# Optimization experiments

Hardware: AMD Instinct MI355X
Metric: run time of the kernel (lower is better)

## Reference

```python
"""Hybrid streaming encoder: one inference step of DEPTH layers for two request groups sharing weights.

Per layer (sandwich RMSNorm: pre-norm in, post-norm on the sub-layer output that is added):
  x += 0.5 * post(SwiGLU_1(pre(x)))                      macaron first half-step
  h = pre(x); p = h @ w_in                               single combined projection whose columns are
      partitioned into gMLP u|v, pooling input, HGRN2 q|f|i|out-gate and 3 per-channel branch gates
  A: chunked gMLP spatial gating, 128-aligned chunks, lower-triangular 128x128 mix per head group
  B: multi-scale trailing mean pooling (windows 2/4/8/16 per channel group) minus token,
     per-group linear map, per-channel scale
  C: HGRN2 gated linear recurrence with 128x128 state per head, exact chunkwise form
  merged = sum_b sigmoid(gate_b) * (o_b @ w_branch_b);   x += post(merged @ w_out)
  x += 0.5 * post(SwiGLU_2(pre(x)))                      macaron second half-step

Inputs: x_prompt (BATCH, SEQ, D_MODEL), x_sample (DEC_BATCH, DEC_SEQ, D_MODEL),
  state_pool (DEPTH, DEC_BATCH, POOL_BUF, B_WIDTH): last 15 pooling-input rows per layer,
  state_hgrn (DEPTH, DEC_BATCH, C_HEADS, C_HEAD_K, C_HEAD_V): HGRN2 recurrent state per layer,
  then the weights (leading DEPTH axis).
Returns the tuple
  (y_prompt      (BATCH, SEQ, D_MODEL),
   y_sample      (DEC_BATCH, DEC_SEQ, D_MODEL),
   pool_prompt   (DEPTH, BATCH, POOL_BUF, B_WIDTH),
   pool_sample   (DEPTH, DEC_BATCH, POOL_BUF, B_WIDTH),
   hgrn_prompt   (DEPTH, BATCH, C_HEADS, C_HEAD_K, C_HEAD_V),
   hgrn_sample   (DEPTH, DEC_BATCH, C_HEADS, C_HEAD_K, C_HEAD_V),
   gmlp_v_sample (DEPTH, DEC_BATCH, DEC_SEQ, A_WIDTH))
"""
import jax, jax.numpy as jnp
from jax import lax

D_MODEL = 1024
BATCH = 2
SEQ = 16384
DEPTH = 4
DEC_BATCH = 8
DEC_SEQ = 64

CHUNK = 64
D_FF = 2816
A_HEADS = 4
A_HEAD = 128
A_WIDTH = A_HEADS * A_HEAD
GMLP_CHUNK = 128
B_GROUPS = 4
B_GROUP = 128
B_WIDTH = B_GROUPS * B_GROUP
POOL_WINDOWS = (2, 4, 8, 16)
POOL_BUF = 15
C_HEADS = 4
C_HEAD_K = 128
C_HEAD_V = 128
C_WIDTH = C_HEADS * C_HEAD_V
HGRN_BLOCK = CHUNK

N_BRANCH = 3
MIX_WIDTH = A_WIDTH + B_WIDTH + C_WIDTH
IN_COLS = 2 * A_WIDTH + B_WIDTH + 4 * C_WIDTH + N_BRANCH * D_MODEL
SPLIT_POINTS = (A_WIDTH, 2 * A_WIDTH, 2 * A_WIDTH + B_WIDTH,
                2 * A_WIDTH + B_WIDTH + C_WIDTH, 2 * A_WIDTH + B_WIDTH + 2 * C_WIDTH,
                2 * A_WIDTH + B_WIDTH + 3 * C_WIDTH, 2 * A_WIDTH + B_WIDTH + 4 * C_WIDTH)
EPS = 1e-6
F_FLOOR = 1e-30


def rms_norm(x, g):
    xf = x.astype(jnp.float32)
    y = xf * lax.rsqrt(jnp.mean(xf * xf, axis=-1, keepdims=True) + EPS)
    return (y * g.astype(jnp.float32)).astype(x.dtype)


def swiglu(x, w_gu, w_down):
    g, u = jnp.split(x @ w_gu, 2, axis=-1)
    return (jax.nn.silu(g) * u) @ w_down


def chunk_gmlp(u, v, w_s, b_s):
    bsz, t, _ = v.shape
    L = min(t, GMLP_CHUNK)
    n = t // L
    vb = v.reshape(bsz, n, L, A_HEADS, A_HEAD)
    w = jnp.tril(w_s[:, :L, :L])
    mixed = jnp.einsum('hts,bnshc->bnthc', w, vb) + b_s[:, :L].T[:, :, None]
    return u * mixed.reshape(bsz, t, A_WIDTH)


def multi_scale_pool(xb, prev, n_prev_valid, w_pool, scale):
    bsz, t, _ = xb.shape
    xp = jnp.concatenate([prev.astype(xb.dtype), xb], axis=1)
    cs = jnp.pad(jnp.cumsum(xp.astype(jnp.float32), axis=1), ((0, 0), (1, 0), (0, 0)))
    avail = jnp.arange(t) + 1 + n_prev_valid
    outs = []
    for g, w in enumerate(POOL_WINDOWS):
        sl = slice(g * B_GROUP, (g + 1) * B_GROUP)
        s = cs[:, POOL_BUF + 1:POOL_BUF + 1 + t, sl] - cs[:, POOL_BUF + 1 - w:POOL_BUF + 1 - w + t, sl]
        cnt = jnp.minimum(avail, w).astype(jnp.float32)
        outs.append(s / cnt[None, :, None] - xb[:, :, sl].astype(jnp.float32))
    pooled = jnp.stack(outs, axis=2)
    y = jnp.einsum('btgc,gcd->btgd', pooled, w_pool.astype(jnp.float32)).reshape(bsz, t, B_WIDTH)
    y = y * scale.astype(jnp.float32)
    return y.astype(xb.dtype), xp[:, -POOL_BUF:]


def hgrn_block(S0, q, k, v, logf):
    L = q.shape[1]
    b = jnp.cumsum(logf, axis=1)
    o_inter = jnp.einsum('blhk,bhkv->blhv', q * jnp.exp(b), S0)
    causal = jnp.tril(jnp.ones((L, L), dtype=bool))[None, :, :, None, None]
    diff = b[:, :, None] - b[:, None, :]
    decay = jnp.where(causal, jnp.exp(jnp.where(causal, diff, 0.0)), 0.0)
    scores = jnp.einsum('bthk,bshk,btshk->bhts', q, k, decay)
    o = o_inter + jnp.einsum('bhts,bshv->bthv', scores, v)
    b_last = b[:, -1]
    S = jnp.exp(b_last)[..., None] * S0 + jnp.einsum('bshk,bshv->bhkv', k * jnp.exp(b_last[:, None] - b), v)
    return S, o


def hgrn2(xq, xf, xi, xg, lb, S0, out_gain):
    bsz, t, _ = xq.shape
    f32 = jnp.float32
    q = jax.nn.silu(xq.astype(f32)) * (C_HEAD_K ** -0.5)
    z = xf.astype(f32)
    lb = lb.astype(f32)
    f = lb + (1.0 - lb) * jax.nn.sigmoid(z)
    logf = jnp.log(jnp.maximum(f, F_FLOOR))
    k = (1.0 - lb) * jax.nn.sigmoid(-z)
    v = xi.astype(f32)
    L = min(t, HGRN_BLOCK)
    n = t // L

    def to_blocks(a, d):
        return a.reshape(bsz, n, L, C_HEADS, d).transpose(1, 0, 2, 3, 4)

    S, o = lax.scan(lambda s, xs: hgrn_block(s, *xs), S0.astype(f32),
                    (to_blocks(q, C_HEAD_K), to_blocks(k, C_HEAD_K), to_blocks(v, C_HEAD_V), to_blocks(logf, C_HEAD_K)))
    o = o.transpose(1, 0, 2, 3, 4).reshape(bsz, t, C_HEADS, C_HEAD_V)
    o = rms_norm(o, out_gain) * jax.nn.silu(xg.astype(f32).reshape(bsz, t, C_HEADS, C_HEAD_V))
    return o.reshape(bsz, t, C_WIDTH).astype(xq.dtype), S


def trunk_layer(x, pool_prev, pool_valid, s_prev, lb, gains, w1_gu, w1_dn, w_in, v_gain, w_s, b_s,
                w_pool, pool_scale, c_gain, w_branch, w_out, w2_gu, w2_dn):
    bsz, t, _ = x.shape
    x = x + 0.5 * rms_norm(swiglu(rms_norm(x, gains[0]), w1_gu, w1_dn), gains[1])
    h = rms_norm(x, gains[2])
    xu, xv, xb, xq, xf, xi, xg, gates = jnp.split(h @ w_in, SPLIT_POINTS, axis=-1)
    u = jax.nn.gelu(xu)
    v = rms_norm(jax.nn.gelu(xv), v_gain)
    o_a = chunk_gmlp(u, v, w_s, b_s)
    o_b, pool_new = multi_scale_pool(xb, pool_prev, pool_valid, w_pool, pool_scale)
    o_c, s_new = hgrn2(xq, xf, xi, xg, lb, s_prev, c_gain)
    y_a = o_a @ w_branch[:A_WIDTH]
    y_b = o_b @ w_branch[A_WIDTH:A_WIDTH + B_WIDTH]
    y_c = o_c @ w_branch[A_WIDTH + B_WIDTH:]
    g = jax.nn.sigmoid(gates.astype(jnp.float32)).astype(x.dtype).reshape(bsz, t, N_BRANCH, D_MODEL)
    merged = g[:, :, 0] * y_a + g[:, :, 1] * y_b + g[:, :, 2] * y_c
    x = x + rms_norm(merged @ w_out, gains[3])
    x = x + 0.5 * rms_norm(swiglu(rms_norm(x, gains[4]), w2_gu, w2_dn), gains[5])
    return x, pool_new, s_new, v


def setup_inputs(seed: int = 0) -> dict:
    key = jax.random.key(seed)
    ks = jax.random.split(key, 20)

    def nrm(k, shape, scale):
        return jax.random.normal(k, shape, jnp.float32) * scale

    return {
        'x_prompt': nrm(ks[0], (BATCH, SEQ, D_MODEL), 1.0),
        'x_sample': nrm(ks[1], (DEC_BATCH, DEC_SEQ, D_MODEL), 1.0),
        'state_pool': nrm(ks[2], (DEPTH, DEC_BATCH, POOL_BUF, B_WIDTH), 1.0),
        'state_hgrn': nrm(ks[3], (DEPTH, DEC_BATCH, C_HEADS, C_HEAD_K, C_HEAD_V), 0.5),
        'norm_gains': 1.0 + nrm(ks[4], (DEPTH, 6, D_MODEL), 0.02),
        'w_ffn1_gu': nrm(ks[5], (DEPTH, D_MODEL, 2 * D_FF), D_MODEL ** -0.5),
        'w_ffn1_down': nrm(ks[6], (DEPTH, D_FF, D_MODEL), D_FF ** -0.5),
        'w_in': nrm(ks[7], (DEPTH, D_MODEL, IN_COLS), D_MODEL ** -0.5),
        'gmlp_v_gain': 1.0 + nrm(ks[8], (DEPTH, A_WIDTH), 0.02),
        'gmlp_w_s': nrm(ks[9], (DEPTH, A_HEADS, GMLP_CHUNK, GMLP_CHUNK), GMLP_CHUNK ** -0.5),
        'gmlp_b_s': 1.0 + nrm(ks[10], (DEPTH, A_HEADS, GMLP_CHUNK), 0.02),
        'pool_w': nrm(ks[11], (DEPTH, B_GROUPS, B_GROUP, B_GROUP), B_GROUP ** -0.5),
        'pool_scale': 1.0 + nrm(ks[12], (DEPTH, B_WIDTH), 0.1),
        'hgrn_lower_bounds': nrm(ks[13], (DEPTH, C_WIDTH), 0.5),
        'hgrn_out_gain': 1.0 + nrm(ks[14], (DEPTH, C_HEAD_V), 0.02),
        'w_branch': nrm(ks[15], (DEPTH, MIX_WIDTH, D_MODEL), A_WIDTH ** -0.5),
        'w_out': nrm(ks[16], (DEPTH, D_MODEL, D_MODEL), D_MODEL ** -0.5),
        'w_ffn2_gu': nrm(ks[17], (DEPTH, D_MODEL, 2 * D_FF), D_MODEL ** -0.5),
        'w_ffn2_down': nrm(ks[18], (DEPTH, D_FF, D_MODEL), D_FF ** -0.5),
    }


def reference(x_prompt, x_sample, state_pool, state_hgrn, norm_gains, w_ffn1_gu, w_ffn1_down, w_in,
              gmlp_v_gain, gmlp_w_s, gmlp_b_s, pool_w, pool_scale, hgrn_lower_bounds, hgrn_out_gain,
              w_branch, w_out, w_ffn2_gu, w_ffn2_down):
    lb_soft = jax.nn.softmax(hgrn_lower_bounds.astype(jnp.float32), axis=0)
    lb_all = jnp.cumsum(lb_soft, axis=0) - lb_soft[0]
    bp = x_prompt.shape[0]
    zero_pool = jnp.zeros((bp, POOL_BUF, B_WIDTH), x_prompt.dtype)
    zero_state = jnp.zeros((bp, C_HEADS, C_HEAD_K, C_HEAD_V), jnp.float32)
    xp, xs = x_prompt, x_sample
    pool_p, pool_s, hg_p, hg_s, v_s = [], [], [], [], []
    for l in range(DEPTH):
        weights = (lb_all[l], norm_gains[l], w_ffn1_gu[l], w_ffn1_down[l], w_in[l], gmlp_v_gain[l],
                   gmlp_w_s[l], gmlp_b_s[l], pool_w[l], pool_scale[l], hgrn_out_gain[l], w_branch[l],
                   w_out[l], w_ffn2_gu[l], w_ffn2_down[l])
        xp, pp, sp, _ = trunk_layer(xp, zero_pool, 0, zero_state, *weights)
        xs, ps, ss, vs = trunk_layer(xs, state_pool[l], POOL_BUF, state_hgrn[l], *weights)
        pool_p.append(pp)
        pool_s.append(ps)
        hg_p.append(sp.astype(state_hgrn.dtype))
        hg_s.append(ss.astype(state_hgrn.dtype))
        v_s.append(vs)
    pool_prompt = jnp.stack(pool_p, axis=0)
    pool_sample = jnp.stack(pool_s, axis=0)
    hgrn_prompt = jnp.stack(hg_p, axis=0)
    hgrn_sample = jnp.stack(hg_s, axis=0)
    gmlp_v_sample = jnp.stack(v_s, axis=0)
    return (xp, xs, pool_prompt, pool_sample, hgrn_prompt, hgrn_sample, gmlp_v_sample)
```

## Files before the change

kernel.hip:

```cpp
#include <hip/hip_runtime.h>
#include <hip/hip_cooperative_groups.h>
#include <cstdio>
namespace cg = cooperative_groups;

#define LAS __attribute__((address_space(3)))
typedef unsigned short u16;
typedef short bf16x8 __attribute__((ext_vector_type(8)));
typedef float f32x4 __attribute__((ext_vector_type(4)));
typedef unsigned u32x4 __attribute__((ext_vector_type(4)));
typedef unsigned u32x2 __attribute__((ext_vector_type(2)));
typedef _Float16 h16x2 __attribute__((ext_vector_type(2)));

#ifndef PHM
#define PHM 0xffff
#endif
#ifndef MULTI_LAUNCH
#define MULTI_LAUNCH 0
#endif

constexpr int MROWS = 33280, MP = 32768, DM = 1024, DFF = 2816, NGU = 5632, NIN = 6656, DEPTH = 4;
constexpr int NCH64 = MROWS / 64;
constexpr float EPS = 1e-6f;
constexpr size_t O_POOLP = 34078720, O_POOLS = 34140160, O_HGP = 34385920, O_HGS = 34910208, O_VS = 37007360;
constexpr size_t COLB = (size_t)MROWS * 512 * 2;
constexpr size_t RA = 0;
constexpr size_t RB = RA + (size_t)MROWS * 1024 * 2;
constexpr size_t RC = RB + 7 * COLB;
constexpr size_t RWF = RC + (size_t)MROWS * 3072 * 2;
constexpr size_t RWF_DN = RWF + (size_t)NGU * 1024 * 2;
constexpr size_t RWM = RWF_DN + (size_t)1024 * DFF * 2;
constexpr size_t RWM_BR = RWM + (size_t)NIN * 1024 * 2;
constexpr size_t RWM_OUT = RWM_BR + (size_t)1024 * 1536 * 2;
constexpr size_t RWM_POOL = RWM_OUT + (size_t)1024 * 1024 * 2;
constexpr size_t RSM = RWM_POOL + (size_t)4 * 128 * 128 * 2;
constexpr size_t WS_END = RSM + (size_t)NCH64 * 4 * 128 * 4;
constexpr int LDS_BYTES = 131072 + 2048;

struct Params { const float* in[19]; float* out; unsigned char* ws; int ph_lo, ph_hi; };
struct Ctx {
    LAS const unsigned* pl;
    __device__ __forceinline__ unsigned long long q(int k) const { const unsigned lo = __builtin_amdgcn_readfirstlane(pl[2 * k]), hi = __builtin_amdgcn_readfirstlane(pl[2 * k + 1]); return ((unsigned long long)hi << 32) | lo; }
    __device__ __forceinline__ const float* in(int k) const { return (const float*)q(k); }
    __device__ __forceinline__ float* out() const { return (float*)q(19); }
    __device__ __forceinline__ unsigned char* ws() const { return (unsigned char*)q(20); }
};

__device__ __forceinline__ float bf2f(unsigned b) { return __uint_as_float(b << 16); }
__device__ __forceinline__ float bflo(unsigned w) { return __uint_as_float(w << 16); }
__device__ __forceinline__ float bfhi(unsigned w) { return __uint_as_float(w & 0xffff0000u); }
__device__ __forceinline__ u16 f2bf(float f) { unsigned u = __float_as_uint(f); u += 0x7FFFu + ((u >> 16) & 1u); return (u16)(u >> 16); }
// ... 211 lines not shown
#pragma unroll
                for (int bj = 0; bj < 2; ++bj) {
                    const u32x4 gw = *(const u32x4*)(G + r * 3072 + br * 1024 + col0 + bj * HALF);
                    u16* op = O + r * 1024 + col0 + bj * HALF;
                    const f32x4 v0 = acc[ai][bj][m][0], v1 = acc[ai][bj][m][1];
                    float o0 = v0[0] * bflo(gw.x), o1 = v0[1] * bfhi(gw.x), o2 = v0[2] * bflo(gw.y), o3 = v0[3] * bfhi(gw.y);
                    float o4 = v1[0] * bflo(gw.z), o5 = v1[1] * bfhi(gw.z), o6 = v1[2] * bflo(gw.w), o7 = v1[3] * bfhi(gw.w);
                    if (br != 0) { const u32x4 pw = *(const u32x4*)op;
                        o0 += bflo(pw.x); o1 += bfhi(pw.x); o2 += bflo(pw.y); o3 += bfhi(pw.y); o4 += bflo(pw.z); o5 += bfhi(pw.z); o6 += bflo(pw.w); o7 += bfhi(pw.w); }
                    u32x4 w; w.x = cvt_pk_bf16(o0, o1); w.y = cvt_pk_bf16(o2, o3); w.z = cvt_pk_bf16(o4, o5); w.w = cvt_pk_bf16(o6, o7);
                    *(u32x4*)op = w; } }
    }
};
}

__device__ void rownorm_phase(const Ctx& p, bool first, float coef, const float* gpost, const float* gpre, bool write_xn) {
    float* X = p.out(); const float* Y = (const float*)(p.ws() + RC); u16* XN = (u16*)(p.ws() + RA);
    const int tid_ = otid(); const int lane = tid_ & 63, wid = tid_ >> 6;
    float4 gp[4], gq[4];
#pragma unroll
    for (int j = 0; j < 4; ++j) { gq[j] = *(const float4*)(gpre + lane * 4 + 256 * j); gp[j] = first ? gq[j] : *(const float4*)(gpost + lane * 4 + 256 * j); }
    for (int row = blockIdx.x * 8 + wid; row < MROWS; row += gridDim.x * 8) {
        const float* src = first ? (row < MP ? p.in(0) + (size_t)row * DM : p.in(1) + (size_t)(row - MP) * DM) : X + (size_t)row * DM;
        float4 x[4];
#pragma unroll
        for (int j = 0; j < 4; ++j) x[j] = *(const float4*)(src + lane * 4 + 256 * j);
        if (!first) {
            float4 y[4]; float ss = 0.f;
#pragma unroll
            for (int j = 0; j < 4; ++j) { y[j] = *(const float4*)(Y + (size_t)row * DM + lane * 4 + 256 * j); ss += y[j].x * y[j].x + y[j].y * y[j].y + y[j].z * y[j].z + y[j].w * y[j].w; }
            ss = wave_sum(ss);
// ... 4 lines not shown
#pragma unroll
        for (int j = 0; j < 4; ++j) *(float4*)(X + (size_t)row * DM + lane * 4 + 256 * j) = x[j];
        if (write_xn) {
            float ss = 0.f;
#pragma unroll
            for (int j = 0; j < 4; ++j) ss += x[j].x * x[j].x + x[j].y * x[j].y + x[j].z * x[j].z + x[j].w * x[j].w;
            ss = wave_sum(ss);
            const float r = rsqrtf(ss * (1.0f / DM) + EPS);
#pragma unroll
            for (int j = 0; j < 4; ++j) { u32x2 w; w.x = cvt_pk_bf16(x[j].x * r * gq[j].x, x[j].y * r * gq[j].y); w.y = cvt_pk_bf16(x[j].z * r * gq[j].z, x[j].w * r * gq[j].w);
                *(u32x2*)(XN + (size_t)row * DM + lane * 4 + 256 * j) = w; }
        }
    }
}

__device__ void convert_mat(LAS unsigned char* lds, const float* src, int ld, u16* dst, int K, int N, bool gu_map) {
    LAS float* tile = (LAS float*)lds;
    const int tid = otid(), nkt = K >> 6, ntiles = nkt * (N >> 6);
    for (int t = blockIdx.x; t < ntiles; t += gridDim.x) {
        const int kt = t % nkt, ntile = t / nkt, nd0 = ntile * 64;
        int sc0 = nd0;
        if (gu_map) { const int pb = nd0 >> 8, h = (nd0 >> 7) & 1, j = nd0 & 127; sc0 = h * DFF + 128 * pb + j; }
        const int kk = tid >> 4, c4 = (tid & 15) * 4;
#pragma unroll
        for (int q = 0; q < 2; ++q) { const float4 v = *(const float4*)(src + (size_t)(kt * 64 + kk + 32 * q) * ld + sc0 + c4);
            LAS float* tp = tile + (kk + 32 * q) * 65 + c4; tp[0] = v.x; tp[1] = v.y; tp[2] = v.z; tp[3] = v.w; }
        __syncthreads();
        const int n = tid >> 3, ks = (tid & 7) * 8;
        float e[8];
#pragma unroll
        for (int i = 0; i < 8; ++i) e[i] = tile[(ks + i) * 65 + n];
        u32x4 w; w.x = cvt_pk_bf16(e[0], e[1]); w.y = cvt_pk_bf16(e[2], e[3]); w.z = cvt_pk_bf16(e[4], e[5]); w.w = cvt_pk_bf16(e[6], e[7]);
        *(u32x4*)(dst + (size_t)(nd0 + n) * K + kt * 64 + ks) = w;
        __syncthreads();
    }
}
__device__ void convert_ffn(const Ctx& p, LAS unsigned char* lds, const float* wgu, const float* wdn) {
    convert_mat(lds, wgu, NGU, (u16*)(p.ws() + RWF), 1024, NGU, true);
    convert_mat(lds, wdn, 1024, (u16*)(p.ws() + RWF_DN), DFF, 1024, false);
}
__device__ void convert_mix(const Ctx& p, LAS unsigned char* lds, int l) {
    convert_mat(lds, p.in(7) + (size_t)l * 1024 * NIN, NIN, (u16*)(p.ws() + RWM), 1024, NIN, false);
    convert_mat(lds, p.in(15) + (size_t)l * 1536 * 1024, 1024, (u16*)(p.ws() + RWM_BR), 1536, 1024, false);
    convert_mat(lds, p.in(16) + (size_t)l * 1024 * 1024, 1024, (u16*)(p.ws() + RWM_OUT), 1024, 1024, false);
    for (int g = 0; g < 4; ++g) convert_mat(lds, p.in(11) + ((size_t)l * 4 + g) * 16384, 128, (u16*)(p.ws() + RWM_POOL) + g * 16384, 128, 128, false);
}

#define MFMA16(a, b, c) __builtin_amdgcn_mfma_f32_16x16x32_bf16((a), (b), (c), 0, 0, 0)
__device__ __forceinline__ bf16x8 ldsfrag(const LAS u16* base, int row, int ld, int k) { return *(const LAS bf16x8*)(base + row * ld + k); }

__device__ void gmlp_unit(const Ctx& p, LAS unsigned char* lds, int l, int unit) {
    const int tid = otid(), wid = tid >> 6, lane = tid & 63, fr = lane & 15, fq = lane >> 4;
    int row0, L, h, bs = -1;
    if (unit < 1024) { row0 = (unit >> 2) * 128; h = unit & 3; L = 128; } else { const int s = unit - 1024; bs = s >> 2; h = s & 3; row0 = MP + bs * 64; L = 64; }
    u16* U = (u16*)(p.ws() + RB); const u16* V = (const u16*)(p.ws() + RB + COLB);
    LAS float* rs = (LAS float*)lds; LAS u16* Vt = (LAS u16*)(lds + 1024); LAS u16* Wl = (LAS u16*)(lds + 35840);
    constexpr int LD = 136;
    {
        const int row = tid >> 2, part = tid & 3; float ss = 0.f;
        if (row < L) {
#pragma unroll
            for (int i = 0; i < 16; ++i) { const u32x4 w = *(const u32x4*)(V + (size_t)(row0 + row) * 512 + part * 128 + i * 8);
                float a; a = bflo(w.x); ss += a * a; a = bfhi(w.x); ss += a * a; a = bflo(w.y); ss += a * a; a = bfhi(w.y); ss += a * a;
                a = bflo(w.z); ss += a * a; a = bfhi(w.z); ss += a * a; a = bflo(w.w); ss += a * a; a = bfhi(w.w); ss += a * a; }
        }
        ss += __shfl_xor(ss, 1); ss += __shfl_xor(ss, 2);
// ... 22 lines not shown
                *(LAS u32x4*)(Wl + t * LD + s0) = w; } }
    }
    __syncthreads();
    if (wid * 16 < L) {
        f32x4 acc[8];
#pragma unroll
        for (int n = 0; n < 8; ++n) acc[n] = (f32x4){0.f, 0.f, 0.f, 0.f};
        const int kmax = (wid * 16 + 15) / 32 + 1;
        for (int ks = 0; ks < kmax; ++ks) { const bf16x8 a = ldsfrag(Wl, wid * 16 + fr, LD, ks * 32 + fq * 8);
#pragma unroll
            for (int n = 0; n < 8; ++n) acc[n] = MFMA16(a, ldsfrag(Vt, n * 16 + fr, LD, ks * 32 + fq * 8), acc[n]); }
        const float* bsp = p.in(10) + (l * 4 + h) * 128;
#pragma unroll
        for (int j = 0; j < 4; ++j) { const int t = wid * 16 + fq * 4 + j; const float bias = bsp[t];
#pragma unroll
            for (int n = 0; n < 8; ++n) { u16* up = U + (size_t)(row0 + t) * 512 + h * 128 + n * 16 + fr; *up = f2bf(bf2f(*up) * (acc[n][j] + bias)); } }
    }
    __syncthreads();
}

__device__ __forceinline__ float hgrn_lb(const float* lbp, int l, int c) {
    const float x0 = lbp[c], x1 = lbp[512 + c], x2 = lbp[1024 + c], x3 = lbp[1536 + c];
    const float m = fmaxf(fmaxf(x0, x1), fmaxf(x2, x3));
    const float e0 = __expf(x0 - m), e1 = __expf(x1 - m), e2 = __expf(x2 - m), e3 = __expf(x3 - m);
    float num = 0.f; if (l >= 1) num += e1; if (l >= 2) num += e2; if (l >= 3) num += e3;
    return num / (e0 + e1 + e2 + e3);
}
__device__ __forceinline__ int chunk_row0(int cq) { return cq < 512 ? cq * 64 : MP + (cq - 512) * 64; }

__device__ void hgrn_a_unit(const Ctx& p, LAS unsigned char* lds, int l, int unit) {
    const int tid = otid(), wid = tid >> 6, lane = tid & 63, fr = lane & 15, fq = lane >> 4;
    const int cq = unit >> 2, h = unit & 3, row0 = chunk_row0(cq);
    const u16* F = (const u16*)(p.ws() + RB + 4 * COLB); const u16* I = (const u16*)(p.ws() + RB + 5 * COLB);
    u16* St = (u16*)(p.ws() + RA) + (size_t)unit * 16384; float* dcy = (float*)(p.ws() + RSM) + (size_t)unit * 128;
    LAS float* segtot = (LAS float*)lds; LAS u16* Kt = (LAS u16*)(lds + 4096); LAS u16* Vt = (LAS u16*)(lds + 22528);
    constexpr int LD = 72;
    const int k = tid & 127, seg = tid >> 7;
    const float lb = hgrn_lb(p.in(13), l, h * 128 + k);
    float lf[16], kk[16]; float run = 0.f;
#pragma unroll
    for (int i = 0; i < 16; ++i) { const u16 zb = F[(size_t)(row0 + seg * 16 + i) * 512 + h * 128 + k]; const float z = (float)__builtin_bit_cast(_Float16, zb);
        const float sg = fsig(z); const float f = lb + (1.0f - lb) * sg; kk[i] = 1.0f - f; run += __logf(fmaxf(f, 1e-30f)); lf[i] = run; }
    segtot[seg * 128 + k] = run;
    { const int s = tid & 63, cg = tid >> 6;
#pragma unroll
// ... 8 lines not shown
        if (seg == 0) dcy[k] = __expf(blast); }
    __syncthreads();
    { f32x4 acc[8];
#pragma unroll
        for (int n = 0; n < 8; ++n) acc[n] = (f32x4){0.f, 0.f, 0.f, 0.f};
#pragma unroll
        for (int ks = 0; ks < 2; ++ks) { const bf16x8 a = ldsfrag(Kt, wid * 16 + fr, LD, ks * 32 + fq * 8);
#pragma unroll
            for (int n = 0; n < 8; ++n) acc[n] = MFMA16(a, ldsfrag(Vt, n * 16 + fr, LD, ks * 32 + fq * 8), acc[n]); }
#pragma unroll
        for (int n = 0; n < 8; ++n) { u32x2 w; w.x = cvt_pk_bf16(acc[n][0], acc[n][1]); w.y = cvt_pk_bf16(acc[n][2], acc[n][3]);
            *(u32x2*)(St + (size_t)(n * 16 + fr) * 128 + wid * 16 + fq * 4) = w; } }
    __syncthreads();
}

__device__ void hgrn_scan_phase(const Ctx& p, int l) {
    u16* SR = (u16*)(p.ws() + RA); const float* dcy = (const float*)(p.ws() + RSM);
    const int gtid = blockIdx.x * blockDim.x + otid(), gsz = gridDim.x * blockDim.x;
    for (int e = gtid; e < 8 * 16384; e += gsz) {
        const int seq = e >> 14, el = e & 16383, b = seq >> 2, h = seq & 3, k = el & 127, v = el >> 7;
        u16* sp = SR + ((size_t)(b * 256) * 4 + h) * 16384 + el; const float* dp = dcy + ((size_t)(b * 256) * 4 + h) * 128 + k;
        float st = 0.f;
        for (int n0 = 0; n0 < 256; n0 += 16) {
            float uu[16], dd[16];
#pragma unroll
            for (int j = 0; j < 16; ++j) { uu[j] = bf2f(sp[(size_t)(n0 + j) * 65536]); dd[j] = dp[(size_t)(n0 + j) * 512]; }
#pragma unroll
            for (int j = 0; j < 16; ++j) { sp[(size_t)(n0 + j) * 65536] = f2bf(st); st = dd[j] * st + uu[j]; }
        }
        p.out()[O_HGP + ((size_t)(l * 2 + b) * 4 + h) * 16384 + k * 128 + v] = st;
    }
    for (int e = gtid; e < 32 * 16384; e += gsz) {
        const int bh = e >> 14, el = e & 16383, k = el & 127, v = el >> 7;
        u16* sp = SR + ((size_t)(512 * 4) + bh) * 16384 + el;
        const float s0 = p.in(3)[((size_t)l * 32 + bh) * 16384 + k * 128 + v];
        const float uu = bf2f(*sp), dd = dcy[((size_t)(512 * 4) + bh) * 128 + k];
        *sp = f2bf(s0);
        p.out()[O_HGS + ((size_t)l * 32 + bh) * 16384 + k * 128 + v] = dd * s0 + uu;
    }
}

__device__ void hgrn_c_unit(const Ctx& p, LAS unsigned char* lds, int l, int unit) {
    const int tid = otid(), wid = tid >> 6, lane = tid & 63, fr = lane & 15, fq = lane >> 4;
    const int cq = unit >> 2, h = unit & 3, row0 = chunk_row0(cq);
    u16* Q = (u16*)(p.ws() + RB + 3 * COLB); const u16* F = (const u16*)(p.ws() + RB + 4 * COLB); const u16* I = (const u16*)(p.ws() + RB + 5 * COLB); const u16* GG = (const u16*)(p.ws() + RB + 6 * COLB);
    const u16* St = (const u16*)(p.ws() + RA) + (size_t)unit * 16384;
    LAS float* segtot = (LAS float*)lds; LAS float* red = (LAS float*)(lds + 2560);
    LAS u16* Qi = (LAS u16*)(lds + 4096); LAS u16* Qh = (LAS u16*)(lds + 21504); LAS u16* Kh = (LAS u16*)(lds + 38912);
    LAS u16* Vt = (LAS u16*)(lds + 56320); LAS u16* Sl = (LAS u16*)(lds + 74752); LAS u16* P = (LAS u16*)(lds + 109568);
    constexpr int LDK = 136, LDS_ = 72;
    const int k = tid & 127, seg = tid >> 7;
    const float lb = hgrn_lb(p.in(13), l, h * 128 + k);
    float lf[16], kk[16]; float run = 0.f;
#pragma unroll
    for (int i = 0; i < 16; ++i) { const u16 zb = F[(size_t)(row0 + seg * 16 + i) * 512 + h * 128 + k]; const float z = (float)__builtin_bit_cast(_Float16, zb);
        const float sg = fsig(z); const float f = lb + (1.0f - lb) * sg; kk[i] = 1.0f - f; run += __logf(fmaxf(f, 1e-30f)); lf[i] = run; }
    segtot[seg * 128 + k] = run;
// ... 37 lines not shown
        float ssq[4];
#pragma unroll
        for (int j = 0; j < 4; ++j) { float s = 0.f;
#pragma unroll
            for (int n = 0; n < 4; ++n) s += acc[n][j] * acc[n][j];
            s += __shfl_xor(s, 1); s += __shfl_xor(s, 2); s += __shfl_xor(s, 4); s += __shfl_xor(s, 8); ssq[j] = s; }
        if (fr == 0) {
#pragma unroll
            for (int j = 0; j < 4; ++j) red[nh * 64 + tt * 16 + fq * 4 + j] = ssq[j]; }
        __syncthreads();
        const float* og = p.in(14) + l * 128;
#pragma unroll
        for (int j = 0; j < 4; ++j) { const int t = tt * 16 + fq * 4 + j; const float r = rsqrtf((red[t] + red[64 + t]) * (1.0f / 128.0f) + EPS);
#pragma unroll
            for (int n = 0; n < 4; ++n) { const int v = (nh * 4 + n) * 16 + fr; const size_t idx = (size_t)(row0 + t) * 512 + h * 128 + v;
                Q[idx] = f2bf(acc[n][j] * r * og[v] * bf2f(GG[idx])); } }
    }
    __syncthreads();
}

__device__ void pool_unit(const Ctx& p, LAS unsigned char* lds, int l, int unit) {
    const int tid = otid(), wid = tid >> 6, lane = tid & 63, fr = lane & 15, fq = lane >> 4;
    const int cq = unit >> 2, g = unit & 3, row0 = chunk_row0(cq);
    const bool samp = cq >= 512; const int bs = cq - 512; const int t0 = samp ? 0 : (cq & 255) * 64;
    const u16* XB = (const u16*)(p.ws() + RB + 2 * COLB); u16* OB = (u16*)(p.ws() + RB + COLB);
    const u16* Wpt = (const u16*)(p.ws() + RWM_POOL) + g * 16384;
    LAS float* Xs = (LAS float*)lds; LAS u16* Wp = (LAS u16*)(lds + 40448); LAS u16* Pp = (LAS u16*)(lds + 75264);
    constexpr int LD = 136;
    for (int c = tid; c < 79 * 16; c += 512) { const int j = c >> 4, cc = (c & 15) * 8; const int tk = t0 - 15 + j;
        LAS float* xp = Xs + j * 128 + cc;
        if (tk >= 0) { const u32x4 w = *(const u32x4*)(XB + (size_t)(row0 - 15 + j) * 512 + g * 128 + cc);
            xp[0] = bflo(w.x); xp[1] = bfhi(w.x); xp[2] = bflo(w.y); xp[3] = bfhi(w.y); xp[4] = bflo(w.z); xp[5] = bfhi(w.z); xp[6] = bflo(w.w); xp[7] = bfhi(w.w); }
        else if (samp) { const float* sp = p.in(2) + ((size_t)(l * 8 + bs) * 15 + j) * 512 + g * 128 + cc;
#pragma unroll
            for (int i = 0; i < 8; ++i) xp[i] = sp[i]; }
        else {
// ... 15 lines not shown
#pragma unroll
        for (int n = 0; n < 4; ++n) acc[n] = (f32x4){0.f, 0.f, 0.f, 0.f};
#pragma unroll
        for (int ks = 0; ks < 4; ++ks) { const bf16x8 a = ldsfrag(Pp, tt * 16 + fr, LD, ks * 32 + fq * 8);
#pragma unroll
            for (int n = 0; n < 4; ++n) acc[n] = MFMA16(a, ldsfrag(Wp, (nh * 4 + n) * 16 + fr, LD, ks * 32 + fq * 8), acc[n]); }
        const float* sc = p.in(12) + l * 512 + g * 128;
#pragma unroll
        for (int n = 0; n < 4; ++n) { const int d = (nh * 4 + n) * 16 + fr; const float scd = sc[d];
#pragma unroll
            for (int j = 0; j < 4; ++j) { const int t = tt * 16 + fq * 4 + j; OB[(size_t)(row0 + t) * 512 + g * 128 + d] = f2bf(acc[n][j] * scd); } }
    }
    __syncthreads();
}

__global__ void __launch_bounds__(512, 2) fwd_mega(Params kp) {
    extern __shared__ __attribute__((aligned(16))) unsigned char lds_raw[];
    LAS unsigned char* lds = (LAS unsigned char*)lds_raw;
    cg::grid_group grid = cg::this_grid();
    { LAS unsigned* pw = (LAS unsigned*)(lds + 131072); const unsigned* src = (const unsigned*)&kp; if (threadIdx.x < sizeof(Params) / 4) pw[threadIdx.x] = src[threadIdx.x]; }
    __syncthreads();
    Ctx p; p.pl = (LAS const unsigned*)(lds + 131072);
    const int ph_lo = __builtin_amdgcn_readfirstlane(p.pl[42]), ph_hi = __builtin_amdgcn_readfirstlane(p.pl[43]);
    for (int ph = ph_lo; ph < ph_hi; ++ph) {
        if (ph > ph_lo) grid.sync();
        const int G = gridDim.x, c = blockIdx.x;
        if (ph == 0) {
            rownorm_phase(p, true, 0.f, nullptr, p.in(4), true);
            convert_ffn(p, lds, p.in(5), p.in(6));
            continue;
        }
        const int l = (ph - 1) / 13, s = (ph - 1) % 13 + 1;
        unsigned char* ws = p.ws();
        switch (s) {
        case 1: case 11: if (PHM & 1) {
            pg8::SchedPlain S; S.o.init(MROWS / 256, NGU / 256, G, c); S.A = (const char*)(ws + RA); S.B = (const char*)(ws + RWF); S.at = (size_t)256 * 1024 * 2; S.bt = (size_t)256 * 1024 * 2;
            pg8::EpiGU E{(u16*)(ws + RB)};
            pg8::gemm_phase(lds, 1024, 1024, 1024, S, E);
        } break;
        case 2: case 12: if (PHM & 2) {
            pg8::SchedPlain S; S.o.init(MROWS / 256, 4, G, c); S.A = (const char*)(ws + RB); S.B = (const char*)(ws + RWF_DN); S.at = (size_t)256 * DFF * 2; S.bt = (size_t)256 * DFF * 2;
            pg8::EpiF32 E{(float*)(ws + RC), 1024};
            pg8::gemm_phase(lds, DFF, DFF, DFF, S, E);
        } break;
        case 3: if (PHM & 4) { const float* gains = p.in(4) + (size_t)l * 6 * 1024; rownorm_phase(p, false, 0.5f, gains + 1024, gains + 2048, true); convert_mix(p, lds, l); } break;
        case 4: if (PHM & 8) {
            pg8::SchedPlain S; S.o.init(MROWS / 256, NIN / 256, G, c); S.A = (const char*)(ws + RA); S.B = (const char*)(ws + RWM); S.at = (size_t)256 * 1024 * 2; S.bt = (size_t)256 * 1024 * 2;
            pg8::EpiIN E{(u16*)(ws + RB), (u16*)(ws + RC)};
            pg8::gemm_phase(lds, 1024, 1024, 1024, S, E);
        } break;
        case 5: for (int it = c; it < 1056 + 2080; it += G) { if (it < 1056) { if (PHM & 16) gmlp_unit(p, lds, l, it); } else { if (PHM & 32) hgrn_a_unit(p, lds, l, it - 1056); } } break;
        case 6: if (PHM & 64) hgrn_scan_phase(p, l); break;
        case 7: for (int it = c; it < 4160; it += G) { if (it < 2080) { if (PHM & 128) hgrn_c_unit(p, lds, l, it); } else { if (PHM & 256) pool_unit(p, lds, l, it - 2080); } } break;
        case 8: if (PHM & 512) {
            pg8::SchedBranch S; S.o.init(MROWS / 256, 4, G, c); S.A0 = (const char*)(ws + RB); S.B = (const char*)(ws + RWM_BR);
            pg8::EpiBranch E{(const u16*)(ws + RC), (u16*)(ws + RA)};
            pg8::gemm_phase(lds, 512, 512, 1536, S, E);
        } break;
        case 9: if (PHM & 1024) {
            pg8::SchedPlain S; S.o.init(MROWS / 256, 4, G, c); S.A = (const char*)(ws + RA); S.B = (const char*)(ws + RWM_OUT); S.at = (size_t)256 * 1024 * 2; S.bt = (size_t)256 * 1024 * 2;
            pg8::EpiF32 E{(float*)(ws + RC), 1024};
            pg8::gemm_phase(lds, 1024, 1024, 1024, S, E);
        } break;
        case 10: { const float* gains = p.in(4) + (size_t)l * 6 * 1024; rownorm_phase(p, false, 1.0f, gains + 3 * 1024, gains + 4 * 1024, true); convert_ffn(p, lds, p.in(17) + (size_t)l * 1024 * NGU, p.in(18) + (size_t)l * DFF * 1024); } break;
        case 13: { const float* gains = p.in(4) + (size_t)l * 6 * 1024; rownorm_phase(p, false, 0.5f, gains + 5 * 1024, gains + (l < DEPTH - 1 ? 6 * 1024 : 0), l < DEPTH - 1);
                 if (l < DEPTH - 1) convert_ffn(p, lds, p.in(5) + (size_t)(l + 1) * 1024 * NGU, p.in(6) + (size_t)(l + 1) * DFF * 1024); } break;
        }
    }
}

constexpr int N_PHASES = 1 + 13 * DEPTH;

extern "C" void kernel_launch(void* const* d_in, const int* in_sizes, int n_in, void* d_out, int out_size, void* d_ws, size_t ws_size, hipStream_t stream) {
    static int grid = 0;
    if (grid == 0) {
        if (n_in != 19 || ws_size < WS_END) { fprintf(stderr, "kernel_launch: need 19 inputs and %zu bytes of workspace (got %d, %zu)\n", (size_t)WS_END, n_in, ws_size); grid = -1; return; }
        int dev = 0, cus = 0, per_cu = 0;
        hipGetDevice(&dev); hipDeviceGetAttribute(&cus, hipDeviceAttributeMultiprocessorCount, dev);
        hipFuncSetAttribute((const void*)fwd_mega, hipFuncAttributeMaxDynamicSharedMemorySize, LDS_BYTES);
        hipOccupancyMaxActiveBlocksPerMultiprocessor(&per_cu, (const void*)fwd_mega, 512, LDS_BYTES);
        if (per_cu < 1) { fprintf(stderr, "kernel_launch: occupancy query says %d blocks per CU\n", per_cu); per_cu = 1; }
        (void)hipGetLastError();
        grid = cus * per_cu;
    }
    if (grid < 0) return;
    Params p{};
    for (int i = 0; i < 19; ++i) p.in[i] = (const float*)d_in[i];
    p.out = (float*)d_out; p.ws = (unsigned char*)d_ws;
#if MULTI_LAUNCH
    for (int ph = 0; ph < N_PHASES; ++ph) { p.ph_lo = ph; p.ph_hi = ph + 1; hipLaunchKernelGGL(fwd_mega, dim3(grid), dim3(512), LDS_BYTES, stream, p); }
#else
    p.ph_lo = 0; p.ph_hi = N_PHASES;
    void* args[] = {&p};
    hipError_t e = hipLaunchCooperativeKernel((const void*)fwd_mega, dim3(grid), dim3(512), args, LDS_BYTES, stream);
    if (e != hipSuccess) fprintf(stderr, "cooperative launch failed: %s (grid %d)\n", hipGetErrorString(e), grid);
#endif
}
```

Baseline: 12.94 ms.

## Replace cooperative grid.sync with hierarchical per-XCD atomic barrier between phases

After the first phase, each grid-wide sync is replaced by a two-level barrier. Blocks first arrive on a counter for their own XCD, then one leader per XCD arrives on a global counter and releases its local blocks through a per-XCD generation word. The aim is to cut the cost of the many phase barriers in the persistent megakernel by reducing contention on one shared atomic location. It also adds a DUP debug macro that can repeat phases for timing (off by default), forceinlines the phase helpers, and adds a per-launch memset of the barrier words plus spin timeouts that could hide a deadlock.

```diff
diff --git a/kernel.hip b/kernel.hip
--- a/kernel.hip
+++ b/kernel.hip
@@ -14,6 +14,10 @@
 #ifndef PHM
 #define PHM 0xffff
 #endif
+#ifndef DUP
+#define DUP 0x0
+#endif
+#define REP(bit) for (int rep_ = 0; rep_ <= ((DUP >> (bit)) & 1); ++rep_)
 #ifndef MULTI_LAUNCH
 #define MULTI_LAUNCH 0
 #endif
@@ -33,7 +37,8 @@
 constexpr size_t RWM_OUT = RWM_BR + (size_t)1024 * 1536 * 2;
 constexpr size_t RWM_POOL = RWM_OUT + (size_t)1024 * 1024 * 2;
 constexpr size_t RSM = RWM_POOL + (size_t)4 * 128 * 128 * 2;
-constexpr size_t WS_END = RSM + (size_t)NCH64 * 4 * 128 * 4;
+constexpr size_t RBAR = RSM + (size_t)NCH64 * 4 * 128 * 4;
+constexpr size_t WS_END = RBAR + 3456 * 4;
 constexpr int LDS_BYTES = 131072 + 2048;
 
 struct Params { const float* in[19]; float* out; unsigned char* ws; int ph_lo, ph_hi; };
@@ -275,7 +280,7 @@
 };
 }
 
-__device__ void rownorm_phase(const Ctx& p, bool first, float coef, const float* gpost, const float* gpre, bool write_xn) {
+__device__ __forceinline__ void rownorm_phase(const Ctx p, bool first, float coef, const float* gpost, const float* gpre, bool write_xn) {
     float* X = p.out(); const float* Y = (const float*)(p.ws() + RC); u16* XN = (u16*)(p.ws() + RA);
     const int tid_ = otid(); const int lane = tid_ & 63, wid = tid_ >> 6;
     float4 gp[4], gq[4];
@@ -310,7 +315,7 @@
     }
 }
 
-__device__ void convert_mat(LAS unsigned char* lds, const float* src, int ld, u16* dst, int K, int N, bool gu_map) {
+__device__ __forceinline__ void convert_mat(LAS unsigned char* lds, const float* src, int ld, u16* dst, int K, int N, bool gu_map) {
     LAS float* tile = (LAS float*)lds;
     const int tid = otid(), nkt = K >> 6, ntiles = nkt * (N >> 6);
     for (int t = blockIdx.x; t < ntiles; t += gridDim.x) {
@@ -331,11 +336,11 @@
         __syncthreads();
     }
 }
-__device__ void convert_ffn(const Ctx& p, LAS unsigned char* lds, const float* wgu, const float* wdn) {
+__device__ __forceinline__ void convert_ffn(const Ctx p, LAS unsigned char* lds, const float* wgu, const float* wdn) {
     convert_mat(lds, wgu, NGU, (u16*)(p.ws() + RWF), 1024, NGU, true);
     convert_mat(lds, wdn, 1024, (u16*)(p.ws() + RWF_DN), DFF, 1024, false);
 }
-__device__ void convert_mix(const Ctx& p, LAS unsigned char* lds, int l) {
+__device__ __forceinline__ void convert_mix(const Ctx p, LAS unsigned char* lds, int l) {
     convert_mat(lds, p.in(7) + (size_t)l * 1024 * NIN, NIN, (u16*)(p.ws() + RWM), 1024, NIN, false);
     convert_mat(lds, p.in(15) + (size_t)l * 1536 * 1024, 1024, (u16*)(p.ws() + RWM_BR), 1536, 1024, false);
     convert_mat(lds, p.in(16) + (size_t)l * 1024 * 1024, 1024, (u16*)(p.ws() + RWM_OUT), 1024, 1024, false);
@@ -345,7 +350,7 @@
 #define MFMA16(a, b, c) __builtin_amdgcn_mfma_f32_16x16x32_bf16((a), (b), (c), 0, 0, 0)
 __device__ __forceinline__ bf16x8 ldsfrag(const LAS u16* base, int row, int ld, int k) { return *(const LAS bf16x8*)(base + row * ld + k); }
 
-__device__ void gmlp_unit(const Ctx& p, LAS unsigned char* lds, int l, int unit) {
+__device__ __forceinline__ void gmlp_unit(const Ctx p, LAS unsigned char* lds, int l, int unit, int wrf = 1) {
     const int tid = otid(), wid = tid >> 6, lane = tid & 63, fr = lane & 15, fq = lane >> 4;
     int row0, L, h, bs = -1;
     if (unit < 1024) { row0 = (unit >> 2) * 128; h = unit & 3; L = 128; } else { const int s = unit - 1024; bs = s >> 2; h = s & 3; row0 = MP + bs * 64; L = 64; }
@@ -398,7 +403,7 @@
 #pragma unroll
         for (int j = 0; j < 4; ++j) { const int t = wid * 16 + fq * 4 + j; const float bias = bsp[t];
 #pragma unroll
-            for (int n = 0; n < 8; ++n) { u16* up = U + (size_t)(row0 + t) * 512 + h * 128 + n * 16 + fr; *up = f2bf(bf2f(*up) * (acc[n][j] + bias)); } }
+            for (int n = 0; n < 8; ++n) { u16* up = U + (size_t)(row0 + t) * 512 + h * 128 + n * 16 + fr; const u16 ov = f2bf(bf2f(*up) * (acc[n][j] + bias)); if (wrf) *up = ov; } }
     }
     __syncthreads();
 }
@@ -412,7 +417,7 @@
 }
 __device__ __forceinline__ int chunk_row0(int cq) { return cq < 512 ? cq * 64 : MP + (cq - 512) * 64; }
 
-__device__ void hgrn_a_unit(const Ctx& p, LAS unsigned char* lds, int l, int unit) {
+__device__ __forceinline__ void hgrn_a_unit(const Ctx p, LAS unsigned char* lds, int l, int unit) {
     const int tid = otid(), wid = tid >> 6, lane = tid & 63, fr = lane & 15, fq = lane >> 4;
     const int cq = unit >> 2, h = unit & 3, row0 = chunk_row0(cq);
     const u16* F = (const u16*)(p.ws() + RB + 4 * COLB); const u16* I = (const u16*)(p.ws() + RB + 5 * COLB);
@@ -451,7 +456,7 @@
     __syncthreads();
 }
 
-__device__ void hgrn_scan_phase(const Ctx& p, int l) {
+__device__ __forceinline__ void hgrn_scan_phase(const Ctx p, int l, int wrf = 1) {
     u16* SR = (u16*)(p.ws() + RA); const float* dcy = (const float*)(p.ws() + RSM);
     const int gtid = blockIdx.x * blockDim.x + otid(), gsz = gridDim.x * blockDim.x;
     for (int e = gtid; e < 8 * 16384; e += gsz) {
@@ -463,21 +468,21 @@
 #pragma unroll
             for (int j = 0; j < 16; ++j) { uu[j] = bf2f(sp[(size_t)(n0 + j) * 65536]); dd[j] = dp[(size_t)(n0 + j) * 512]; }
 #pragma unroll
-            for (int j = 0; j < 16; ++j) { sp[(size_t)(n0 + j) * 65536] = f2bf(st); st = dd[j] * st + uu[j]; }
-        }
-        p.out()[O_HGP + ((size_t)(l * 2 + b) * 4 + h) * 16384 + k * 128 + v] = st;
+            for (int j = 0; j < 16; ++j) { if (wrf) sp[(size_t)(n0 + j) * 65536] = f2bf(st); st = dd[j] * st + uu[j]; }
+        }
+        if (wrf) p.out()[O_HGP + ((size_t)(l * 2 + b) * 4 + h) * 16384 + k * 128 + v] = st;
     }
     for (int e = gtid; e < 32 * 16384; e += gsz) {
         const int bh = e >> 14, el = e & 16383, k = el & 127, v = el >> 7;
         u16* sp = SR + ((size_t)(512 * 4) + bh) * 16384 + el;
         const float s0 = p.in(3)[((size_t)l * 32 + bh) * 16384 + k * 128 + v];
         const float uu = bf2f(*sp), dd = dcy[((size_t)(512 * 4) + bh) * 128 + k];
-        *sp = f2bf(s0);
-        p.out()[O_HGS + ((size_t)l * 32 + bh) * 16384 + k * 128 + v] = dd * s0 + uu;
-    }
-}
-
-__device__ void hgrn_c_unit(const Ctx& p, LAS unsigned char* lds, int l, int unit) {
+        if (wrf) *sp = f2bf(s0);
+        if (wrf) p.out()[O_HGS + ((size_t)l * 32 + bh) * 16384 + k * 128 + v] = dd * s0 + uu;
+    }
+}
+
+__device__ __forceinline__ void hgrn_c_unit(const Ctx p, LAS unsigned char* lds, int l, int unit, int wrf = 1) {
     const int tid = otid(), wid = tid >> 6, lane = tid & 63, fr = lane & 15, fq = lane >> 4;
     const int cq = unit >> 2, h = unit & 3, row0 = chunk_row0(cq);
     u16* Q = (u16*)(p.ws() + RB + 3 * COLB); const u16* F = (const u16*)(p.ws() + RB + 4 * COLB); const u16* I = (const u16*)(p.ws() + RB + 5 * COLB); const u16* GG = (const u16*)(p.ws() + RB + 6 * COLB);
@@ -545,12 +550,12 @@
         for (int j = 0; j < 4; ++j) { const int t = tt * 16 + fq * 4 + j; const float r = rsqrtf((red[t] + red[64 + t]) * (1.0f / 128.0f) + EPS);
 #pragma unroll
             for (int n = 0; n < 4; ++n) { const int v = (nh * 4 + n) * 16 + fr; const size_t idx = (size_t)(row0 + t) * 512 + h * 128 + v;
-                Q[idx] = f2bf(acc[n][j] * r * og[v] * bf2f(GG[idx])); } }
-    }
-    __syncthreads();
-}
-
-__device__ void pool_unit(const Ctx& p, LAS unsigned char* lds, int l, int unit) {
+                const u16 ov = f2bf(acc[n][j] * r * og[v] * bf2f(GG[idx])); if (wrf) Q[idx] = ov; } }
+    }
+    __syncthreads();
+}
+
+__device__ __forceinline__ void pool_unit(const Ctx p, LAS unsigned char* lds, int l, int unit) {
     const int tid = otid(), wid = tid >> 6, lane = tid & 63, fr = lane & 15, fq = lane >> 4;
     const int cq = unit >> 2, g = unit & 3, row0 = chunk_row0(cq);
     const bool samp = cq >= 512; const int bs = cq - 512; const int t0 = samp ? 0 : (cq & 255) * 64;
@@ -596,16 +601,75 @@
     __syncthreads();
 }
 
+
+#define XB_TMO      128
+#define XB_XCNT(j)  (256  + 64 * (j))
+#define XB_XSUB(j)  (1280 + 64 * (j))
+#define XB_XGEN(j)  (2304 + 64 * (j))
+#define XB_TOP      3328
+#define XB_TOPGEN   3392
+#define XCD_BAR_WORDS 3456
+#define XB_SPIN_CAP (1u << 20)
+__device__ __forceinline__ unsigned xb_ld(unsigned* p)              { return __hip_atomic_load(p, __ATOMIC_RELAXED, __HIP_MEMORY_SCOPE_AGENT); }
+__device__ __forceinline__ unsigned xb_add(unsigned* p, unsigned v) { return __hip_atomic_fetch_add(p, v, __ATOMIC_RELAXED, __HIP_MEMORY_SCOPE_AGENT); }
+__device__ __forceinline__ unsigned xb_xcc_id() { return (unsigned)__builtin_amdgcn_s_getreg((3 << 11) | 20) & 0xFu; }
+#define XB_SPIN(cond, bar) do { unsigned _sp = 0; while (cond) { __builtin_amdgcn_s_sleep(1); \
+    if ((++_sp & 255u) == 0u) { if (xb_ld(&(bar)[XB_TMO])) break; if (_sp > XB_SPIN_CAP) { atomicAdd(&(bar)[XB_TMO], 1u); break; } } } } while (0)
+__device__ __forceinline__ void xcd_barrier_complete(unsigned* bar, unsigned x, unsigned& nloc, unsigned& nx) {
+    const unsigned G = gridDim.x;
+    unsigned sum, cnt, mine, sp = 0u;
+    for (;;) {
+        sum = 0u; cnt = 0u; mine = 0u;
+#pragma unroll
+        for (unsigned j = 0; j < 16; ++j) { const unsigned c = xb_ld(&bar[XB_XCNT(j)]); sum += c; cnt += (c > 0u) ? 1u : 0u; mine = (j == x) ? c : mine; }
+        if (sum == G) break;
+        __builtin_amdgcn_s_sleep(1);
+        if ((++sp & 255u) == 0u) { if (xb_ld(&bar[XB_TMO])) break; if (sp > XB_SPIN_CAP) { atomicAdd(&bar[XB_TMO], 1u); break; } }
+    }
+    nloc = mine > 0u ? mine : 1u; nx = cnt > 0u ? cnt : 1u;
+}
+__device__ __forceinline__ void xcd_barrier(unsigned* bar, volatile LAS unsigned* st) {
+    asm volatile("s_waitcnt vmcnt(0)" ::: "memory");
+    __syncthreads();
+    if (threadIdx.x == 0) {
+        const unsigned x = xb_xcc_id();
+        __builtin_amdgcn_s_waitcnt(0);
+        unsigned nloc = st[0], nx = st[1];
+        if (nloc == 0u) { xcd_barrier_complete(bar, x, nloc, nx); st[0] = nloc; st[1] = nx; }
+        const unsigned old = xb_add(&bar[XB_XSUB(x)], 1u);
+        const unsigned gen = old / nloc;
+        if (old + 1u == (gen + 1u) * nloc) {
+            __builtin_amdgcn_fence(__ATOMIC_RELEASE, "agent");
+            asm volatile("s_waitcnt vmcnt(0)" ::: "memory");
+            const unsigned og = xb_add(&bar[XB_TOP], 1u);
+            const unsigned tg = og / nx;
+            if (og + 1u == (tg + 1u) * nx) xb_add(&bar[XB_TOPGEN], 1u);
+            else XB_SPIN(xb_ld(&bar[XB_TOPGEN]) == tg, bar);
+            __builtin_amdgcn_fence(__ATOMIC_ACQUIRE, "agent");
+            xb_add(&bar[XB_XGEN(x)], 1u);
+            asm volatile("s_waitcnt vmcnt(0)" ::: "memory");
+        } else {
+            XB_SPIN(xb_ld(&bar[XB_XGEN(x)]) == gen, bar);
+            __builtin_amdgcn_fence(__ATOMIC_ACQUIRE, "agent");
+            asm volatile("s_waitcnt vmcnt(0)" ::: "memory");
+        }
+    }
+    __syncthreads();
+}
+
 __global__ void __launch_bounds__(512, 2) fwd_mega(Params kp) {
     extern __shared__ __attribute__((aligned(16))) unsigned char lds_raw[];
     LAS unsigned char* lds = (LAS unsigned char*)lds_raw;
     cg::grid_group grid = cg::this_grid();
-    { LAS unsigned* pw = (LAS unsigned*)(lds + 131072); const unsigned* src = (const unsigned*)&kp; if (threadIdx.x < sizeof(Params) / 4) pw[threadIdx.x] = src[threadIdx.x]; }
-    __syncthreads();
+    { LAS unsigned* pw = (LAS unsigned*)(lds + 131072); const unsigned* src = (const unsigned*)&kp; if (threadIdx.x < sizeof(Params) / 4) pw[threadIdx.x] = src[threadIdx.x];
+      if (threadIdx.x >= 128 && threadIdx.x < 132) pw[threadIdx.x] = 0u; }
+    __syncthreads();
+    volatile LAS unsigned* bst = (volatile LAS unsigned*)(lds + 131072 + 512);
+    if (threadIdx.x == 0) (void)xb_add(&((unsigned*)(kp.ws + RBAR))[XB_XCNT(xb_xcc_id())], 1u);
     Ctx p; p.pl = (LAS const unsigned*)(lds + 131072);
     const int ph_lo = __builtin_amdgcn_readfirstlane(p.pl[42]), ph_hi = __builtin_amdgcn_readfirstlane(p.pl[43]);
     for (int ph = ph_lo; ph < ph_hi; ++ph) {
-        if (ph > ph_lo) grid.sync();
+        if (ph > ph_lo) { if (ph == ph_lo + 1) grid.sync(); else xcd_barrier((unsigned*)(p.ws() + RBAR), bst); }
         const int G = gridDim.x, c = blockIdx.x;
         if (ph == 0) {
             rownorm_phase(p, true, 0.f, nullptr, p.in(4), true);
@@ -618,35 +682,35 @@
         case 1: case 11: if (PHM & 1) {
             pg8::SchedPlain S; S.o.init(MROWS / 256, NGU / 256, G, c); S.A = (const char*)(ws + RA); S.B = (const char*)(ws + RWF); S.at = (size_t)256 * 1024 * 2; S.bt = (size_t)256 * 1024 * 2;
             pg8::EpiGU E{(u16*)(ws + RB)};
-            pg8::gemm_phase(lds, 1024, 1024, 1024, S, E);
+            REP(0) pg8::gemm_phase(lds, 1024, 1024, 1024, S, E);
         } break;
         case 2: case 12: if (PHM & 2) {
             pg8::SchedPlain S; S.o.init(MROWS / 256, 4, G, c); S.A = (const char*)(ws + RB); S.B = (const char*)(ws + RWF_DN); S.at = (size_t)256 * DFF * 2; S.bt = (size_t)256 * DFF * 2;
             pg8::EpiF32 E{(float*)(ws + RC), 1024};
-            pg8::gemm_phase(lds, DFF, DFF, DFF, S, E);
+            REP(1) pg8::gemm_phase(lds, DFF, DFF, DFF, S, E);
         } break;
-        case 3: if (PHM & 4) { const float* gains = p.in(4) + (size_t)l * 6 * 1024; rownorm_phase(p, false, 0.5f, gains + 1024, gains + 2048, true); convert_mix(p, lds, l); } break;
+        case 3: if (PHM & 4) { const float* gains = p.in(4) + (size_t)l * 6 * 1024; REP(11) rownorm_phase(p, false, rep_ ? 0.f : 0.5f, gains + 1024, gains + 2048, true); REP(7) convert_mix(p, lds, l); } break;
         case 4: if (PHM & 8) {
             pg8::SchedPlain S; S.o.init(MROWS / 256, NIN / 256, G, c); S.A = (const char*)(ws + RA); S.B = (const char*)(ws + RWM); S.at = (size_t)256 * 1024 * 2; S.bt = (size_t)256 * 1024 * 2;
             pg8::EpiIN E{(u16*)(ws + RB), (u16*)(ws + RC)};
-            pg8::gemm_phase(lds, 1024, 1024, 1024, S, E);
+            REP(2) pg8::gemm_phase(lds, 1024, 1024, 1024, S, E);
         } break;
-        case 5: for (int it = c; it < 1056 + 2080; it += G) { if (it < 1056) { if (PHM & 16) gmlp_unit(p, lds, l, it); } else { if (PHM & 32) hgrn_a_unit(p, lds, l, it - 1056); } } break;
-        case 6: if (PHM & 64) hgrn_scan_phase(p, l); break;
-        case 7: for (int it = c; it < 4160; it += G) { if (it < 2080) { if (PHM & 128) hgrn_c_unit(p, lds, l, it); } else { if (PHM & 256) pool_unit(p, lds, l, it - 2080); } } break;
+        case 5: for (int it = c; it < 1056 + 2080; it += G) { if (it < 1056) { if (PHM & 16) REP(8) gmlp_unit(p, lds, l, it, osgpr(rep_ == 0 ? 1 : 0)); } else { if (PHM & 32) REP(5) hgrn_a_unit(p, lds, l, it - 1056); } } break;
+        case 6: if (PHM & 64) REP(9) hgrn_scan_phase(p, l, osgpr(rep_ == 0 ? 1 : 0)); break;
+        case 7: for (int it = c; it < 4160; it += G) { if (it < 2080) { if (PHM & 128) REP(10) hgrn_c_unit(p, lds, l, it, osgpr(rep_ == 0 ? 1 : 0)); } else { if (PHM & 256) REP(6) pool_unit(p, lds, l, it - 2080); } } break;
         case 8: if (PHM & 512) {
             pg8::SchedBranch S; S.o.init(MROWS / 256, 4, G, c); S.A0 = (const char*)(ws + RB); S.B = (const char*)(ws + RWM_BR);
             pg8::EpiBranch E{(const u16*)(ws + RC), (u16*)(ws + RA)};
-            pg8::gemm_phase(lds, 512, 512, 1536, S, E);
+            REP(3) pg8::gemm_phase(lds, 512, 512, 1536, S, E);
         } break;
         case 9: if (PHM & 1024) {
             pg8::SchedPlain S; S.o.init(MROWS / 256, 4, G, c); S.A = (const char*)(ws + RA); S.B = (const char*)(ws + RWM_OUT); S.at = (size_t)256 * 1024 * 2; S.bt = (size_t)256 * 1024 * 2;
             pg8::EpiF32 E{(float*)(ws + RC), 1024};
-            pg8::gemm_phase(lds, 1024, 1024, 1024, S, E);
+            REP(4) pg8::gemm_phase(lds, 1024, 1024, 1024, S, E);
         } break;
-        case 10: { const float* gains = p.in(4) + (size_t)l * 6 * 1024; rownorm_phase(p, false, 1.0f, gains + 3 * 1024, gains + 4 * 1024, true); convert_ffn(p, lds, p.in(17) + (size_t)l * 1024 * NGU, p.in(18) + (size_t)l * DFF * 1024); } break;
-        case 13: { const float* gains = p.in(4) + (size_t)l * 6 * 1024; rownorm_phase(p, false, 0.5f, gains + 5 * 1024, gains + (l < DEPTH - 1 ? 6 * 1024 : 0), l < DEPTH - 1);
-                 if (l < DEPTH - 1) convert_ffn(p, lds, p.in(5) + (size_t)(l + 1) * 1024 * NGU, p.in(6) + (size_t)(l + 1) * DFF * 1024); } break;
+        case 10: { const float* gains = p.in(4) + (size_t)l * 6 * 1024; REP(11) rownorm_phase(p, false, rep_ ? 0.f : 1.0f, gains + 3 * 1024, gains + 4 * 1024, true); REP(12) convert_ffn(p, lds, p.in(17) + (size_t)l * 1024 * NGU, p.in(18) + (size_t)l * DFF * 1024); } break;
+        case 13: { const float* gains = p.in(4) + (size_t)l * 6 * 1024; REP(11) rownorm_phase(p, false, rep_ ? 0.f : 0.5f, gains + 5 * 1024, gains + (l < DEPTH - 1 ? 6 * 1024 : 0), l < DEPTH - 1);
+                 if (l < DEPTH - 1) REP(12) convert_ffn(p, lds, p.in(5) + (size_t)(l + 1) * 1024 * NGU, p.in(6) + (size_t)(l + 1) * DFF * 1024); } break;
         }
     }
 }
@@ -669,6 +733,7 @@
     Params p{};
     for (int i = 0; i < 19; ++i) p.in[i] = (const float*)d_in[i];
     p.out = (float*)d_out; p.ws = (unsigned char*)d_ws;
+    (void)hipMemsetAsync((unsigned char*)d_ws + RBAR, 0, 3456 * 4, stream);
 #if MULTI_LAUNCH
     for (int ph = 0; ph < N_PHASES; ++ph) { p.ph_lo = ph; p.ph_hi = ph + 1; hipLaunchKernelGGL(fwd_mega, dim3(grid), dim3(512), LDS_BYTES, stream, p); }
 #else
```

After: 11.70 ms. -9.6%, faster.
